# Performance work log

Measured on AMD Instinct MI355X. Metric: run time of the kernel, lower is better.

The kernel has to match this reference:

```python
"""One inference step of a 2-layer hybrid streaming encoder trunk (YOCO-style dual path).

Layer pattern (DEPTH=2): [HGRN2 gated linear recurrence + squared-ReLU MLP] then
[differential attention over ONE shared K/V + squared-ReLU MLP]. Sandwich RMSNorm around
every sub-layer. Chunk-causal streaming with CHUNK=64 frames.

Inputs:
  x_prompt   (BATCH, SEQ, D_MODEL)          first SEQ frames of BATCH new streams (pos 0..SEQ-1)
  x_sample   (DEC_BATCH, DEC_SEQ, D_MODEL)  next DEC_SEQ frames of DEC_BATCH running streams
  state_hgrn (N_A_LAYERS, DEC_BATCH, H_A, DK_A, DV_A)  carried HGRN2 matrix state per A layer
  cache_k    (DEC_BATCH, PAST_LEN, N_KV_B, 2*DH_B)     shared K rows (post-rotary, [k1|k2])
  cache_v    (DEC_BATCH, PAST_LEN, N_KV_B, 2*DH_B)     shared V rows
  + weights (see setup_inputs).
Outputs (tuple):
  y_prompt          (BATCH, SEQ, D_MODEL)
  y_sample          (DEC_BATCH, DEC_SEQ, D_MODEL)
  state_hgrn_prompt (N_A_LAYERS, BATCH, H_A, DK_A, DV_A)      final HGRN2 states of the prompt streams
  k_prompt          (BATCH, SEQ, N_KV_B, 2*DH_B)               shared K rows of the prompt frames
  v_prompt          (BATCH, SEQ, N_KV_B, 2*DH_B)               shared V rows of the prompt frames
  state_hgrn_sample (N_A_LAYERS, DEC_BATCH, H_A, DK_A, DV_A)  updated HGRN2 states
  k_sample          (DEC_BATCH, DEC_SEQ, N_KV_B, 2*DH_B)       new shared K rows
  v_sample          (DEC_BATCH, DEC_SEQ, N_KV_B, 2*DH_B)       new shared V rows
"""
import math
import jax, jax.numpy as jnp
from jax import lax

D_MODEL = 1024
BATCH = 2
SEQ = 16384
DEPTH = 2
DEC_BATCH = 32
DEC_SEQ = 64
PAST_LEN = 4096

CHUNK = 64
Q_BLOCK = 128
N_A_LAYERS = max(1, DEPTH // 2)
N_B_LAYERS = DEPTH - N_A_LAYERS
HGRN_EXPAND = 128
H_A = D_MODEL // HGRN_EXPAND
DK_A = HGRN_EXPAND
DV_A = D_MODEL // H_A
D_A = H_A * DK_A
H_B = 8
DH_B = D_MODEL // (2 * H_B)
N_KV_B = 4
G_B = H_B // N_KV_B
ROT_DIM = DH_B // 4
ROPE_THETA = 500000.0
LAMBDA_INIT_SCALE = 0.3
D_FF = 4 * D_MODEL
EPS = 1e-6


def rms_norm(x, gain):
    xf = x.astype(jnp.float32)
    y = xf * lax.rsqrt(jnp.mean(xf * xf, axis=-1, keepdims=True) + EPS)
    return (y * gain.astype(jnp.float32)).astype(x.dtype)


def squared_relu_mlp(h, w_up, w_down):
    u = jax.nn.relu(h @ w_up)
    return (u * u) @ w_down


def hgrn2_chunk_step(S, blk):
    """Per-token causal gated linear recurrence over one block of C frames.
    S (B,H,dk,dv); q,k,g (B,C,H,dk); v (B,C,H,dv); g = log forget gate."""
    q, k, v, g = blk
    C = q.shape[1]
    b = jnp.cumsum(g, axis=1)
    causal = jnp.tril(jnp.ones((C, C), dtype=bool))
    diff = b[:, :, None] - b[:, None, :]
    decay = jnp.where(causal[None, :, :, None, None], jnp.exp(jnp.minimum(diff, 0.0)), 0.0)
    scores = jnp.einsum('bthd,btshd,bshd->bhts', q, decay, k)
    o = (jnp.einsum('bhts,bshv->bthv', scores, v)
         + jnp.einsum('bthd,bhdv->bthv', q * jnp.exp(b), S))
    b_last = b[:, -1]
    S = (jnp.exp(b_last)[..., None] * S
         + jnp.einsum('bshd,bshv->bhdv', k * jnp.exp(b_last[:, None] - b), v))
    return S, o


def hgrn2_mixer(h, S0, w_in, lb, g_gain, w_out):
    """HGRN2: f = lb + (1-lb) sigmoid(W_f x), S_t = diag(f_t) S_{t-1} + (1-f_t) i_t^T, o_t = S_t^T q_t."""
    B, L, _ = h.shape
    q, f, i, gate = jnp.split(h @ w_in, 4, axis=-1)
    forget = lb + (1.0 - lb) * jax.nn.sigmoid(f.astype(jnp.float32))
    heads = lambda t, d: t.reshape(B, L, H_A, d)
    q = heads(jax.nn.silu(q.astype(jnp.float32)) * DK_A ** -0.5, DK_A)
    k = heads(1.0 - forget, DK_A)
    g = heads(jnp.log(forget), DK_A)
    v = heads(i.astype(jnp.float32), DV_A)
    C = min(CHUNK, L)
    n = L // C
    to_blocks = lambda t: t.reshape(B, n, C, H_A, t.shape[-1]).transpose(1, 0, 2, 3, 4)
    S, o = lax.scan(hgrn2_chunk_step, S0.astype(jnp.float32),
                    (to_blocks(q), to_blocks(k), to_blocks(v), to_blocks(g)))
    o = o.transpose(1, 0, 2, 3, 4).reshape(B, L, H_A, DV_A)
    o = rms_norm(o, g_gain) * jax.nn.silu(heads(gate, DV_A).astype(jnp.float32))
    return o.reshape(B, L, D_A).astype(h.dtype) @ w_out, S


def rope_partial(x, pos):
    """Rotary on the first ROT_DIM dims of each DH_B head half. x (B,L,H,2,DH_B), pos (L,)."""
    inv_freq = ROPE_THETA ** (-jnp.arange(0, ROT_DIM, 2, dtype=jnp.float32) / ROT_DIM)
    ang = pos.astype(jnp.float32)[:, None] * inv_freq[None, :]
    cos = jnp.cos(ang)[None, :, None, None, :]
    sin = jnp.sin(ang)[None, :, None, None, :]
    xr = x[..., :ROT_DIM].astype(jnp.float32)
    x1, x2 = xr[..., :ROT_DIM // 2], xr[..., ROT_DIM // 2:]
    rot = jnp.concatenate([x1 * cos - x2 * sin, x2 * cos + x1 * sin], axis=-1).astype(x.dtype)
    return jnp.concatenate([rot, x[..., ROT_DIM:]], axis=-1)


def shared_kv(h, norm_kv, w_kv, pos):
    B, L, _ = h.shape
    k, v = jnp.split(rms_norm(h, norm_kv) @ w_kv, 2, axis=-1)
    k = rope_partial(k.reshape(B, L, N_KV_B, 2, DH_B), pos).reshape(B, L, N_KV_B, 2 * DH_B)
    v = v.reshape(B, L, N_KV_B, 2 * DH_B)
    return k, v


def diff_attention(h, k_all, v_all, q_pos, k_pos, w_q, lq1, lk1, lq2, lk2, sub_gain, w_out, lam_init):
    """Differential attention: (softmax(q1 k1^T) - lambda softmax(q2 k2^T)) V, block-causal chunk mask."""
    B, L, _ = h.shape
    Lk = k_all.shape[1]
    q = rope_partial((h @ w_q).reshape(B, L, H_B, 2, DH_B), q_pos)
    lam = (jnp.exp(jnp.sum(lq1.astype(jnp.float32) * lk1.astype(jnp.float32)))
           - jnp.exp(jnp.sum(lq2.astype(jnp.float32) * lk2.astype(jnp.float32))) + lam_init)
    k = k_all.reshape(B, Lk, N_KV_B, 2, DH_B)
    v = v_all.astype(jnp.float32)
    k_chunk = k_pos // CHUNK
    QB = min(Q_BLOCK, L)
    nb = L // QB
    q_blocks = q.reshape(B, nb, QB, N_KV_B, G_B, 2, DH_B).transpose(1, 0, 2, 3, 4, 5, 6)
    qc_blocks = (q_pos // CHUNK).reshape(nb, QB)

    def block(args):
        qb, qc = args
        s = jnp.einsum('bqkgmd,bskmd->bkgmqs', qb, k,
                       preferred_element_type=jnp.float32) * DH_B ** -0.5
        mask = k_chunk[None, :] <= qc[:, None]
        p = jax.nn.softmax(jnp.where(mask, s, -jnp.inf), axis=-1)
        a = p[:, :, :, 0] - lam * p[:, :, :, 1]
        return jnp.einsum('bkgqs,bskv->bqkgv', a, v)

    o = lax.map(block, (q_blocks, qc_blocks))
    o = o.transpose(1, 0, 2, 3, 4, 5).reshape(B, L, H_B, 2 * DH_B)
    o = rms_norm(o, sub_gain) * (1.0 - lam_init)
    return o.reshape(B, L, H_B * 2 * DH_B).astype(h.dtype) @ w_out


def setup_inputs(seed: int = 0) -> dict:
    key = jax.random.key(seed)
    ks = iter(jax.random.split(key, 32))
    nrm = lambda shape, scale: jax.random.normal(next(ks), shape, jnp.float32) * scale
    gain = lambda shape: 1.0 + nrm(shape, 0.02)
    return {
        "x_prompt": nrm((BATCH, SEQ, D_MODEL), 1.0),
        "x_sample": nrm((DEC_BATCH, DEC_SEQ, D_MODEL), 1.0),
        "state_hgrn": nrm((N_A_LAYERS, DEC_BATCH, H_A, DK_A, DV_A), 0.5),
        "cache_k": nrm((DEC_BATCH, PAST_LEN, N_KV_B, 2 * DH_B), 1.0),
        "cache_v": nrm((DEC_BATCH, PAST_LEN, N_KV_B, 2 * DH_B), 1.0),
        "norm_mix_pre": gain((DEPTH, D_MODEL)),
        "norm_mix_post": gain((DEPTH, D_MODEL)),
        "norm_mlp_pre": gain((DEPTH, D_MODEL)),
        "norm_mlp_post": gain((DEPTH, D_MODEL)),
        "w_up": nrm((DEPTH, D_MODEL, D_FF), D_MODEL ** -0.5),
        "w_down": nrm((DEPTH, D_FF, D_MODEL), D_FF ** -0.5),
        "w_in_a": nrm((N_A_LAYERS, D_MODEL, 4 * D_A), D_MODEL ** -0.5),
        "lb_logits": nrm((DEPTH, D_A), 0.5),
        "gnorm_a": gain((N_A_LAYERS, DV_A)),
        "w_out_a": nrm((N_A_LAYERS, D_A, D_MODEL), D_A ** -0.5),
        "norm_kv": gain((D_MODEL,)),
        "w_kv": nrm((D_MODEL, 2 * N_KV_B * 2 * DH_B), D_MODEL ** -0.5),
        "w_q_b": nrm((N_B_LAYERS, D_MODEL, H_B * 2 * DH_B), D_MODEL ** -0.5),
        "lam_q1": nrm((N_B_LAYERS, DH_B), 0.1),
        "lam_k1": nrm((N_B_LAYERS, DH_B), 0.1),
        "lam_q2": nrm((N_B_LAYERS, DH_B), 0.1),
        "lam_k2": nrm((N_B_LAYERS, DH_B), 0.1),
        "subln_b": gain((N_B_LAYERS, 2 * DH_B)),
        "w_out_b": nrm((N_B_LAYERS, H_B * 2 * DH_B, D_MODEL), (H_B * 2 * DH_B) ** -0.5),
    }


def reference(x_prompt, x_sample, state_hgrn, cache_k, cache_v,
              norm_mix_pre, norm_mix_post, norm_mlp_pre, norm_mlp_post, w_up, w_down,
              w_in_a, lb_logits, gnorm_a, w_out_a, norm_kv, w_kv,
              w_q_b, lam_q1, lam_k1, lam_q2, lam_k2, subln_b, w_out_b):
    lb_all = jnp.cumsum(jax.nn.softmax(lb_logits.astype(jnp.float32), axis=0), axis=0)

    def trunk(x, S0, past_k, past_v):
        B, L, _ = x.shape
        pos0 = 0 if past_k is None else past_k.shape[1]
        pos = pos0 + jnp.arange(L, dtype=jnp.int32)
        h = x
        states = []
        k_new = v_new = k_all = v_all = k_pos = None
        for l in range(DEPTH):
            u = rms_norm(h, norm_mix_pre[l])
            if l < N_A_LAYERS:
                mix, S = hgrn2_mixer(u, S0[l], w_in_a[l], lb_all[l], gnorm_a[l], w_out_a[l])
                states.append(S)
            else:
                j = l - N_A_LAYERS
                if j == 0:
                    k_new, v_new = shared_kv(h, norm_kv, w_kv, pos)
                    if past_k is None:
                        k_all, v_all = k_new, v_new
                    else:
                        k_all = jnp.concatenate([past_k.astype(k_new.dtype), k_new], axis=1)
                        v_all = jnp.concatenate([past_v.astype(v_new.dtype), v_new], axis=1)
                    k_pos = jnp.arange(k_all.shape[1], dtype=jnp.int32)
                lam_init = 0.8 - 0.6 * math.exp(-LAMBDA_INIT_SCALE * l)
                mix = diff_attention(u, k_all, v_all, pos, k_pos, w_q_b[j], lam_q1[j], lam_k1[j],
                                     lam_q2[j], lam_k2[j], subln_b[j], w_out_b[j], lam_init)
            h = h + rms_norm(mix, norm_mix_post[l])
            h = h + rms_norm(squared_relu_mlp(rms_norm(h, norm_mlp_pre[l]), w_up[l], w_down[l]),
                             norm_mlp_post[l])
        return h, jnp.stack(states), k_new, v_new

    S0_prompt = jnp.zeros((N_A_LAYERS, x_prompt.shape[0], H_A, DK_A, DV_A), jnp.float32)
    y_prompt, state_hgrn_prompt, k_prompt, v_prompt = trunk(x_prompt, S0_prompt, None, None)
    y_sample, state_hgrn_sample, k_sample, v_sample = trunk(x_sample, state_hgrn, cache_k, cache_v)
    return (y_prompt, y_sample, state_hgrn_prompt, k_prompt, v_prompt,
            state_hgrn_sample, k_sample, v_sample)
```

## Files before the change

### kernel.hip

```cpp
#include <hip/hip_runtime.h>
#include <hip/hip_cooperative_groups.h>
#include <cstdio>
#include <cstdint>
namespace cg = cooperative_groups;

namespace pg8 {
#define PG8_LAS __attribute__((address_space(3)))
typedef unsigned short bf16_t;
typedef short bf16x8 __attribute__((ext_vector_type(8)));
typedef float f32x4 __attribute__((ext_vector_type(4)));
typedef unsigned u32x4 __attribute__((ext_vector_type(4)));
constexpr int BM = 256, BK = 64, HALF = 128, HTB = HALF * BK * 2  , STAGE_BYTES = 8 * HTB, NXCD = 8, WGM = 8;

__host__ __device__ __forceinline__ int lds_byte(int r, int c) { const int st = (r >> 4) * 2 + (c >> 5), rr = r & 15, cc = c & 31, ob = rr * 64 + cc * 2; return st * 1024 + (ob ^ (((ob >> 9) & 1) << 5)); }
__host__ __device__ __forceinline__ void stage_rc(int b, int& R, int& C) { const int st = b / 1024, sb = b % 1024, swz = sb ^ (((sb >> 9) & 1) << 5); R = (st >> 1) * 16 + swz / 64; C = (st & 1) * 32 + (swz % 64) / 2; }
__host__ __device__ __forceinline__ int perm32(int rho) { const int n = rho >> 4, i = rho & 15; return 8 * (i >> 2) + 4 * n + (i & 3); }

struct Unit { int pm, pn, ko; };
struct Gemm { const bf16_t* A; const bf16_t* Bt; int M, N, K, ld; };

struct StaticOrder {
    int nM, nN, nwg, G, c;
    __host__ __device__ void init(int M, int N, int G_, int c_) { nM = M / BM; nN = N / BM; nwg = nM * nN; G = G_; c = c_; }
    __host__ __device__ bool next(int i, Unit& u) const {
// ... 395 lines not shown
        } else {
            const f32x4* pp = (const f32x4*)((const float*)(ws + WS_QB) + (size_t)(m - MP) * 1024) + lane;
#pragma unroll
            for (int j = 0; j < 4; ++j) { f32x4 a = pp[64 * j];
#pragma unroll
                for (int ks = 1; ks < 8; ++ks) a = a + pp[(size_t)ks * 2048 * 256 + 64 * j];
                mv[j] = a; }
        }
#pragma unroll
        for (int j = 0; j < 4; ++j) s += (mv[j].x * mv[j].x + mv[j].y * mv[j].y) + (mv[j].z * mv[j].z + mv[j].w * mv[j].w);
        s = wave_sum(s);
        const float r1 = rsqrtf(s * (1.f / 1024.f) + EPS);
#pragma unroll
        for (int j = 0; j < 4; ++j) hv[j] = hv[j] + mv[j] * r1 * gp[j];
        if (LAST) {
#pragma unroll
            for (int j = 0; j < 4; ++j) ((f32x4*)(Y + (size_t)m * 1024))[lane + 64 * j] = hv[j];
        } else {
            u32x2 w[4]; float s2 = 0.f;
#pragma unroll
            for (int j = 0; j < 4; ++j) { w[j].x = pk2(hv[j].x, hv[j].y); w[j].y = pk2(hv[j].z, hv[j].w);
                const float a = bflo(w[j].x), b = bfhi(w[j].x), c = bflo(w[j].y), d = bfhi(w[j].y); s2 += (a * a + b * b) + (c * c + d * d); }
            s2 = wave_sum(s2);
            if (lane == 0) RINV[m] = rsqrtf(s2 * (1.f / 1024.f) + EPS);
            u32x2* o = (u32x2*)(XB + (size_t)m * 1024) + lane;
#pragma unroll
            for (int j = 0; j < 4; ++j) o[64 * j] = w[j];
        }
    }
}

DI void hgrn_a(const Params& p, ldsp lds, int tid, int lane, int wave) {
    unsigned char* ws = p.ws;
    const bf16_t* G = (const bf16_t*)(ws + WS_G); const bf16_t* VB = (const bf16_t*)(ws + WS_VB); bf16_t* UT = (bf16_t*)(ws + WS_UT); float* DEC = (float*)(ws + WS_DEC);
    LAS float* TOT = (LAS float*)(lds + 36864); LAS float* DECL = (LAS float*)(lds + 38912);
    const int d = tid & 127, tq = tid >> 7, r = lane & 31, h = lane >> 5;
    float gv[16]; unsigned short vv[16];
#define HA_LOAD(u_) do { const int cg_ = (u_) >> 3, hh_ = (u_) & 7; const size_t o_ = (size_t)(cg_ * 64 + 16 * tq) * 1024 + hh_ * 128 + d; \
        _Pragma("unroll") for (int i = 0; i < 16; ++i) { gv[i] = bf2f(G[o_ + (size_t)i * 1024]); vv[i] = VB[o_ + (size_t)i * 1024]; } } while (0)
    int unit = blockIdx.x;
    if (unit < NCHUNK * 8) HA_LOAD(unit);
    for (; unit < NCHUNK * 8; unit += gridDim.x) {
        const int cgi = unit >> 3, hh = unit & 7;
        float bl[16], kk[16];
        { float c = 0.f;
#pragma unroll
          for (int i = 0; i < 16; ++i) { kk[i] = 1.f - __expf(gv[i]); c += gv[i]; bl[i] = c; }
          TOT[tq * 128 + d] = c; }
        { u32x4 x0, x1;
          x0.x = vv[0] | ((unsigned)vv[1] << 16); x0.y = vv[2] | ((unsigned)vv[3] << 16); x0.z = vv[4] | ((unsigned)vv[5] << 16); x0.w = vv[6] | ((unsigned)vv[7] << 16);
          x1.x = vv[8] | ((unsigned)vv[9] << 16); x1.y = vv[10] | ((unsigned)vv[11] << 16); x1.z = vv[12] | ((unsigned)vv[13] << 16); x1.w = vv[14] | ((unsigned)vv[15] << 16);
          *(LAS u32x4*)(lds + 18432 + d * 144 + tq * 32) = x0; *(LAS u32x4*)(lds + 18432 + d * 144 + tq * 32 + 16) = x1; }
        if (unit + (int)gridDim.x < NCHUNK * 8) HA_LOAD(unit + (int)gridDim.x);
        __syncthreads();
        float off = 0.f, blast = 0.f;
#pragma unroll
        for (int j = 0; j < 4; ++j) { const float t = TOT[j * 128 + d]; blast += t; if (j < tq) off += t; }
        { u32x4 w0, w1; float e[16];
#pragma unroll
          for (int i = 0; i < 16; ++i) e[i] = kk[i] * __expf(blast - (bl[i] + off));
          w0.x = pk2(e[0], e[1]); w0.y = pk2(e[2], e[3]); w0.z = pk2(e[4], e[5]); w0.w = pk2(e[6], e[7]); w1.x = pk2(e[8], e[9]); w1.y = pk2(e[10], e[11]); w1.z = pk2(e[12], e[13]); w1.w = pk2(e[14], e[15]);
          *(LAS u32x4*)(lds + d * 144 + tq * 32) = w0; *(LAS u32x4*)(lds + d * 144 + tq * 32 + 16) = w1; }
        if (tq == 0) { const float dc = __expf(blast); DECL[d] = dc; DEC[(size_t)(cgi * 8 + hh) * 128 + d] = dc; }
        __syncthreads();
        const int bm = wave >> 1;
#pragma unroll
        for (int q = 0; q < 2; ++q) {
            const int bn = 2 * (wave & 1) + q;
            f32x16 acc = zero16();
#pragma unroll
            for (int ks = 0; ks < 4; ++ks) {
                const bf16x8 a = *(const LAS bf16x8*)(lds + 18432 + (32 * bm + r) * 144 + (16 * ks + 8 * h) * 2);
                const bf16x8 b = *(const LAS bf16x8*)(lds + (32 * bn + r) * 144 + (16 * ks + 8 * h) * 2);
                acc = mfma32(a, b, acc);
            }
            if (cgi < NCHP) {
                bf16_t* up = UT + ((size_t)(cgi * 8 + hh) * 128) * 128 + 32 * bn + r;
#pragma unroll
                for (int reg = 0; reg < 16; ++reg) up[(size_t)(32 * bm + crow(reg, h)) * 128] = f2bf(acc[reg]);
            } else {
                const int bs = cgi - NCHP; const int dk = 32 * bn + r; const float dc = DECL[dk];
                const size_t base = ((size_t)(bs * 8 + hh) * 128 + dk) * 128;
#pragma unroll
                for (int g4 = 0; g4 < 4; ++g4) { const int dv0 = 32 * bm + 8 * g4 + 4 * h;
                    const f32x4 s0 = *(const f32x4*)(p.in[I_STATE] + base + dv0);
                    f32x4 o; o.x = dc * s0.x + acc[4 * g4]; o.y = dc * s0.y + acc[4 * g4 + 1]; o.z = dc * s0.z + acc[4 * g4 + 2]; o.w = dc * s0.w + acc[4 * g4 + 3];
                    *(f32x4*)(p.out + O_SS + base + dv0) = o; }
            }
        }
        __syncthreads();
    }
#undef HA_LOAD
}
DI void hgrn_scan(const Params& p, int tid) {
    unsigned char* ws = p.ws;
    const bf16_t* UT = (const bf16_t*)(ws + WS_UT); const float* DEC = (const float*)(ws + WS_DEC); bf16_t* ST = (bf16_t*)(p.out + O_KP);
    for (int e2 = blockIdx.x * 512 + tid; e2 < 2 * 8 * 128 * 64; e2 += gridDim.x * 512) {
        const int bh = e2 >> 13, rem = e2 & 8191, dv = rem >> 6, dk2 = (rem & 63) * 2, b = bh >> 3, hh = bh & 7;
        f32x2 S = {0.f, 0.f};
#pragma unroll 8
        for (int c = 0; c < 256; ++c) {
            const int cgi = b * 256 + c; const size_t base = ((size_t)(cgi * 8 + hh) * 128 + dv) * 128 + dk2;
            const unsigned uw = *(const unsigned*)(UT + base); const f32x2 u = {bflo(uw), bfhi(uw)}; const f32x2 dc = *(const f32x2*)(DEC + (size_t)(cgi * 8 + hh) * 128 + dk2);
            *(unsigned*)(ST + base) = pk2(S.x, S.y);
            S = dc * S + u;
        }
        float* o = p.out + O_SP + ((size_t)(b * 8 + hh) * 128 + dk2) * 128 + dv;
        o[0] = S.x; o[128] = S.y;
    }
}
DI void hgrn_c(const Params& p, ldsp lds, int tid, int lane, int wave) {
    unsigned char* ws = p.ws;
    const bf16_t* G = (const bf16_t*)(ws + WS_G); const bf16_t* VB = (const bf16_t*)(ws + WS_VB); const bf16_t* QB = (const bf16_t*)(ws + WS_QB); const bf16_t* GATE = (const bf16_t*)(ws + WS_GATE);
    const bf16_t* ST = (const bf16_t*)(p.out + O_KP); bf16_t* OB = (bf16_t*)(ws + WS_OB); const float* gn = p.in[I_GNORM];
    LAS float* TOT = (LAS float*)(lds + 105472); LAS float* RED = (LAS float*)(lds + 107520);
    LAS bf16_t* QT = (LAS bf16_t*)(lds); LAS bf16_t* KT = (LAS bf16_t*)(lds + 17408); LAS bf16_t* QH = (LAS bf16_t*)(lds + 34816); LAS bf16_t* STl = (LAS bf16_t*)(lds + 70656);
    const int d = tid & 127, tq = tid >> 7, r = lane & 31, h = lane >> 5;
    const int dvb = wave & 3, tb = wave >> 2;
    float gv[16]; unsigned short vv[16], qq[16]; u32x4 stg[4];
#define HC_LOAD(u_) do { const int cg_ = (u_) >> 3, hh_ = (u_) & 7; const size_t o_ = (size_t)(cg_ * 64 + 16 * tq) * 1024 + hh_ * 128 + d; \
        _Pragma("unroll") for (int i = 0; i < 16; ++i) { gv[i] = bf2f(G[o_ + (size_t)i * 1024]); vv[i] = VB[o_ + (size_t)i * 1024]; qq[i] = QB[o_ + (size_t)i * 1024]; } \
        if (cg_ < NCHP) { const bf16_t* sp_ = ST + (size_t)(cg_ * 8 + hh_) * 16384; \
            _Pragma("unroll") for (int i = 0; i < 4; ++i) { const int idx_ = tid + 512 * i; stg[i] = *(const u32x4*)(sp_ + (idx_ >> 4) * 128 + (idx_ & 15) * 8); } } } while (0)
    int unit = blockIdx.x;
    if (unit < NCHUNK * 8) HC_LOAD(unit);
    for (; unit < NCHUNK * 8; unit += gridDim.x) {
        const int cgi = unit >> 3, hh = unit & 7, row0 = cgi * 64;
        const size_t orow = (size_t)(row0 + 32 * tb + r) * 1024 + hh * 128;
        u32x2 gt[4];
#pragma unroll
        for (int g4 = 0; g4 < 4; ++g4) gt[g4] = *(const u32x2*)(GATE + orow + 32 * dvb + 8 * g4 + 4 * h);
        float bl[16];
        { float c = 0.f;
#pragma unroll
          for (int i = 0; i < 16; ++i) { c += gv[i]; bl[i] = c; }
          TOT[tq * 128 + d] = c; }
        if (cgi < NCHP) {
#pragma unroll
            for (int i = 0; i < 4; ++i) { const int idx = tid + 512 * i, dv = idx >> 4, c8 = idx & 15; *(LAS u32x4*)(lds + 70656 + dv * 272 + c8 * 16) = stg[i]; }
        } else {
            const float* sp = p.in[I_STATE] + (size_t)((cgi - NCHP) * 8 + hh) * 16384;
#pragma unroll 8
            for (int i = 0; i < 32; ++i) { const int e = tid + 512 * i, dk = e >> 7, dv = e & 127; STl[dv * 136 + dk] = f2bf(sp[e]); }
        }
        __syncthreads();
        { float off = 0.f;
#pragma unroll
          for (int j = 0; j < 4; ++j) { const float t = TOT[j * 128 + d]; if (j < tq) off += t; }
          const float bmid = TOT[d] + TOT[128 + d];
#pragma unroll
          for (int i = 0; i < 16; ++i) { const int t = 16 * tq + i; const float bt = bl[i] + off, kk = 1.f - __expf(gv[i]), qv = bf2f(qq[i]);
              QT[t * 136 + d] = f2bf(qv * __expf(bt - bmid)); KT[t * 136 + d] = f2bf(kk * __expf(bmid - bt)); QH[t * 136 + d] = f2bf(qv * __expf(bt)); }
          u32x4 x0, x1;
          x0.x = vv[0] | ((unsigned)vv[1] << 16); x0.y = vv[2] | ((unsigned)vv[3] << 16); x0.z = vv[4] | ((unsigned)vv[5] << 16); x0.w = vv[6] | ((unsigned)vv[7] << 16);
          x1.x = vv[8] | ((unsigned)vv[9] << 16); x1.y = vv[10] | ((unsigned)vv[11] << 16); x1.z = vv[12] | ((unsigned)vv[13] << 16); x1.w = vv[14] | ((unsigned)vv[15] << 16);
          *(LAS u32x4*)(lds + 52224 + d * 144 + tq * 32) = x0; *(LAS u32x4*)(lds + 52224 + d * 144 + tq * 32 + 16) = x1; }
        if (unit + (int)gridDim.x < NCHUNK * 8) HC_LOAD(unit + (int)gridDim.x);
        __syncthreads();
        f32x16 o = zero16();
        for (int sb = 0; sb <= tb; ++sb) {
            f32x16 sc = zero16();
#pragma unroll
            for (int ks = 0; ks < 8; ++ks) {
                const bf16x8 a = *(const LAS bf16x8*)(lds + 17408 + (32 * sb + r) * 272 + (16 * ks + 8 * h) * 2);
                const bf16x8 b = *(const LAS bf16x8*)(lds + (32 * tb + r) * 272 + (16 * ks + 8 * h) * 2);
                sc = mfma32(a, b, sc);
            }
            if (sb == tb) {
#pragma unroll
                for (int reg = 0; reg < 16; ++reg) if (crow(reg, h) > r) sc[reg] = 0.f;
            }
#pragma unroll
            for (int s2 = 0; s2 < 2; ++s2) {
                const int kb = 32 * sb + 16 * s2 + 4 * h;
                const s16x4 lo = *(const LAS s16x4*)(lds + 52224 + (32 * dvb + r) * 144 + kb * 2);
                const s16x4 hi = *(const LAS s16x4*)(lds + 52224 + (32 * dvb + r) * 144 + (kb + 8) * 2);
                const bf16x8 a = (bf16x8){lo[0], lo[1], lo[2], lo[3], hi[0], hi[1], hi[2], hi[3]};
                o = mfma32(a, pack8(sc, s2), o);
            }
        }
#pragma unroll
        for (int ks = 0; ks < 8; ++ks) {
            const bf16x8 a = *(const LAS bf16x8*)(lds + 70656 + (32 * dvb + r) * 272 + (16 * ks + 8 * h) * 2);
            const bf16x8 b = *(const LAS bf16x8*)(lds + 34816 + (32 * tb + r) * 272 + (16 * ks + 8 * h) * 2);
            o = mfma32(a, b, o);
        }
        float ssq = 0.f;
#pragma unroll
        for (int reg = 0; reg < 16; ++reg) ssq += o[reg] * o[reg];
        ssq += __shfl_xor(ssq, 32);
        if (h == 0) RED[(tb * 4 + dvb) * 32 + r] = ssq;
        __syncthreads();
        const float tot = (RED[(tb * 4 + 0) * 32 + r] + RED[(tb * 4 + 1) * 32 + r]) + (RED[(tb * 4 + 2) * 32 + r] + RED[(tb * 4 + 3) * 32 + r]);
        const float rn = rsqrtf(tot * (1.f / 128.f) + EPS);
#pragma unroll
        for (int g4 = 0; g4 < 4; ++g4) { const int dv0 = 32 * dvb + 8 * g4 + 4 * h;
            const f32x4 gg = *(const f32x4*)(gn + dv0);
            u32x2 w; w.x = pk2(o[4 * g4] * rn * gg.x * bflo(gt[g4].x), o[4 * g4 + 1] * rn * gg.y * bfhi(gt[g4].x)); w.y = pk2(o[4 * g4 + 2] * rn * gg.z * bflo(gt[g4].y), o[4 * g4 + 3] * rn * gg.w * bfhi(gt[g4].y));
            *(u32x2*)(OB + orow + dv0) = w; }
        __syncthreads();
    }
#undef HC_LOAD
}

constexpr int A_KB0 = 0, A_KBS = 17408, A_VB0 = 34816, A_VBS = 20480, A_ITEM = 76800;
DI void a_ld_bf(u32x4& a, u32x4& b, const bf16_t* T, int rowbase, int kvh, int tid) {
    const int k0 = tid >> 4, c8 = tid & 15;
    a = *(const u32x4*)(T + (size_t)(rowbase + k0) * 512 + kvh * 128 + c8 * 8); b = *(const u32x4*)(T + (size_t)(rowbase + 32 + k0) * 512 + kvh * 128 + c8 * 8);
}
DI void a_st_bf(ldsp buf, int stride, const u32x4& a, const u32x4& b, int tid) {
    const int k0 = tid >> 4, c8 = tid & 15;
    *(LAS u32x4*)(buf + k0 * stride + c8 * 16) = a; *(LAS u32x4*)(buf + (32 + k0) * stride + c8 * 16) = b;
}
DI void a_ld_f32(u32x4 (&st)[4], const float* C, int ctile, int tid) {
    const int k0 = tid >> 5, c4 = tid & 31;
#pragma unroll
    for (int i = 0; i < 4; ++i) st[i] = *(const u32x4*)(C + (size_t)(ctile * 64 + 16 * i + k0) * 512 + c4 * 4);
}
DI void a_st_f32(ldsp buf, int stride, const u32x4 (&st)[4], int tid) {
    const int k0 = tid >> 5, c4 = tid & 31;
#pragma unroll
    for (int i = 0; i < 4; ++i) { u32x2 w; w.x = pk2(__uint_as_float(st[i].x), __uint_as_float(st[i].y)); w.y = pk2(__uint_as_float(st[i].z), __uint_as_float(st[i].w));
        *(LAS u32x2*)(buf + (16 * i + k0) * stride + c4 * 8) = w; }
}
DI void a_qk(f32x16& p0, f32x16& p1, ldsp kb, int koff, const bf16x8 (&qr)[4]) {
    const f32x16 z = zero16();
#pragma unroll
    for (int d0 = 0; d0 < 4; ++d0) {
        const bf16x8 a0 = *(const LAS bf16x8*)(kb + koff + d0 * 32);
        const bf16x8 a1 = *(const LAS bf16x8*)(kb + koff + 32 * 272 + d0 * 32);
        p0 = mfma32(a0, qr[d0], d0 ? p0 : z); p1 = mfma32(a1, qr[d0], d0 ? p1 : z);
    }
}
// ... 327 lines not shown
    DI void done(const Unit&) const {}
};
DI void run_gemm_mix(ldsp lds, unsigned char* ws, const bf16_t* A, const bf16_t* Bt, int K) {
    { pg8::Gemm g{A, Bt, MP, 1024, K, K}; pg8::StaticOrder S; S.init(MP, 1024, (int)gridDim.x, (int)blockIdx.x); EpiMix E{ws};
      pg8::gemm_phase<EpiMix, pg8::StaticOrder, true, true>(lds, g, S, E); }
    { pg8::Gemm g{A, Bt, M, 1024, K / 8, K}; SplitSchedK S{(int)gridDim.x, (int)blockIdx.x, K / 8}; EpiPart E{(float*)(ws + WS_QB), K / 8};
      pg8::gemm_phase<EpiPart, SplitSchedK, false, true>(lds, g, S, E); }
}
template <class Epi> DI void run_gemm(ldsp lds, const bf16_t* A, const bf16_t* Bt, int N, int K, const Epi& E) {
    pg8::Gemm g{A, Bt, M, N, K, K}; pg8::StaticOrder S; S.init(M, N, (int)gridDim.x, (int)blockIdx.x);
    pg8::gemm_phase<Epi, pg8::StaticOrder, true, true>(lds, g, S, E);
}
#ifndef MK_LAST_PHASE
#define MK_LAST_PHASE 99
#endif
__global__ void __launch_bounds__(512, 2) yoco_fwd(Params p) {
    extern __shared__ __attribute__((aligned(16))) unsigned char lds_raw[];
    cg::grid_group grid = cg::this_grid();
    ldsp lds = (ldsp)lds_raw;
    const int tid = threadIdx.x, lane = tid & 63, wave = __builtin_amdgcn_readfirstlane(tid >> 6);
    unsigned char* ws = p.ws;
    float* RINV = (float*)(ws + WS_RINV); bf16_t* XB = (bf16_t*)(ws + WS_XB); bf16_t* MIXB = (bf16_t*)(ws + WS_MIXB); bf16_t* OB = (bf16_t*)(ws + WS_OB); bf16_t* HB = (bf16_t*)(ws + WS_HB);
#define SEAM(k) xcd_barrier(bar)
#define PH(k) ((p.mask >> (k)) & 1u)
    volatile LAS unsigned* xst = (volatile LAS unsigned*)(lds + 147200);
    if (tid < 2) xst[tid] = 0u;
    phase0(p, lds, tid, lane, wave, PH(0));
    grid.sync();
    XcdBarrier bar = xcd_barrier_post((unsigned*)(ws + WS_CTL) + 4096, xst);
    if (PH(1)) { EpiIn E{ws, p.in[I_LB]}; run_gemm(lds, XB, (const bf16_t*)(ws + WS_WIN), 4096, 1024, E); }
    SEAM(1);
    if (PH(2)) hgrn_a(p, lds, tid, lane, wave);
    SEAM(2);
    if (PH(3)) hgrn_scan(p, tid);
    SEAM(3);
    if (PH(4)) hgrn_c(p, lds, tid, lane, wave);
    SEAM(4);
    if (PH(5)) run_gemm_mix(lds, ws, OB, (const bf16_t*)(ws + WS_WOA), 1024);
    SEAM(5);
    if (PH(6)) thin_phase<false, false>(p, p.in[I_NMIXPOST], lane, wave);
    SEAM(6);
    if (PH(7)) { EpiUp E{ws}; run_gemm(lds, XB, (const bf16_t*)(ws + WS_WUP0), 4096, 1024, E); }
    SEAM(7);
    if (PH(8)) run_gemm_mix(lds, ws, HB, (const bf16_t*)(ws + WS_WDN0), 4096);
    SEAM(8);
    if (PH(9)) thin_phase<false, false>(p, p.in[I_NMLPPOST], lane, wave);
    SEAM(9);
    if (PH(10)) { EpiKvq E{ws, p.out}; run_gemm(lds, XB, (const bf16_t*)(ws + WS_WKVQ), 2048, 1024, E); }
    SEAM(10);
    if (PH(11)) attn_phase(p, lds, tid, lane, wave);
    SEAM(11);
    if (PH(12)) run_gemm_mix(lds, ws, OB, (const bf16_t*)(ws + WS_WOB), 1024);
    SEAM(12);
    if (PH(13)) thin_phase<false, false>(p, p.in[I_NMIXPOST] + 1024, lane, wave);
    SEAM(13);
    if (PH(14)) { EpiUp E{ws}; run_gemm(lds, XB, (const bf16_t*)(ws + WS_WUP1), 4096, 1024, E); }
    SEAM(14);
    if (PH(15)) run_gemm_mix(lds, ws, HB, (const bf16_t*)(ws + WS_WDN1), 4096);
    SEAM(15);
    if (PH(16)) thin_phase<false, true>(p, p.in[I_NMLPPOST] + 1024, lane, wave);
#undef PH
#undef SEAM
}
}

extern "C" void kernel_launch(void* const* d_in, const int* in_sizes, int n_in, void* d_out, int out_size, void* d_ws, size_t ws_size, hipStream_t stream) {
    static int grid = 0;
    if (grid == 0) {
// ... 21 lines not shown
```

Measured before the change: 4.292 ms.

## Replace per-chunk HGRN scan with run-level summaries and in-register state recurrence

The three-step HGRN path (per-chunk outer products, a global 256-step serial scan, then output) becomes two steps. First, each block accumulates the state contribution of a run of 16 chunks in registers and writes one fp32 summary per run. The output step then rebuilds its starting state from the earlier runs and carries the state through its chunks in registers, so one grid barrier and the bf16 per-chunk state round-trip through global memory are gone. In exchange, parallelism in the output step is limited to 512 runs, and later runs pay a serial prefix combine over up to 15 summaries.

After: 4.246 ms. Within noise of the previous version (-1.1%).

```diff
diff --git a/kernel.hip b/kernel.hip
--- a/kernel.hip
+++ b/kernel.hip
@@ -451,173 +451,187 @@
 
 DI void hgrn_a(const Params& p, ldsp lds, int tid, int lane, int wave) {
     unsigned char* ws = p.ws;
-    const bf16_t* G = (const bf16_t*)(ws + WS_G); const bf16_t* VB = (const bf16_t*)(ws + WS_VB); bf16_t* UT = (bf16_t*)(ws + WS_UT); float* DEC = (float*)(ws + WS_DEC);
+    const bf16_t* G = (const bf16_t*)(ws + WS_G); const bf16_t* VB = (const bf16_t*)(ws + WS_VB); float* RU = (float*)(ws + WS_UT); float* RD = (float*)(ws + WS_DEC);
     LAS float* TOT = (LAS float*)(lds + 36864); LAS float* DECL = (LAS float*)(lds + 38912);
-    const int d = tid & 127, tq = tid >> 7, r = lane & 31, h = lane >> 5;
+    const int d = tid & 127, tq = tid >> 7, r = lane & 31, h = lane >> 5, bm = wave >> 1;
     float gv[16]; unsigned short vv[16];
 #define HA_LOAD(u_) do { const int cg_ = (u_) >> 3, hh_ = (u_) & 7; const size_t o_ = (size_t)(cg_ * 64 + 16 * tq) * 1024 + hh_ * 128 + d; \
         _Pragma("unroll") for (int i = 0; i < 16; ++i) { gv[i] = bf2f(G[o_ + (size_t)i * 1024]); vv[i] = VB[o_ + (size_t)i * 1024]; } } while (0)
-    int unit = blockIdx.x;
-    if (unit < NCHUNK * 8) HA_LOAD(unit);
-    for (; unit < NCHUNK * 8; unit += gridDim.x) {
-        const int cgi = unit >> 3, hh = unit & 7;
-        float bl[16], kk[16];
-        { float c = 0.f;
-#pragma unroll
-          for (int i = 0; i < 16; ++i) { kk[i] = 1.f - __expf(gv[i]); c += gv[i]; bl[i] = c; }
-          TOT[tq * 128 + d] = c; }
-        { u32x4 x0, x1;
-          x0.x = vv[0] | ((unsigned)vv[1] << 16); x0.y = vv[2] | ((unsigned)vv[3] << 16); x0.z = vv[4] | ((unsigned)vv[5] << 16); x0.w = vv[6] | ((unsigned)vv[7] << 16);
-          x1.x = vv[8] | ((unsigned)vv[9] << 16); x1.y = vv[10] | ((unsigned)vv[11] << 16); x1.z = vv[12] | ((unsigned)vv[13] << 16); x1.w = vv[14] | ((unsigned)vv[15] << 16);
-          *(LAS u32x4*)(lds + 18432 + d * 144 + tq * 32) = x0; *(LAS u32x4*)(lds + 18432 + d * 144 + tq * 32 + 16) = x1; }
-        if (unit + (int)gridDim.x < NCHUNK * 8) HA_LOAD(unit + (int)gridDim.x);
-        __syncthreads();
-        float off = 0.f, blast = 0.f;
-#pragma unroll
-        for (int j = 0; j < 4; ++j) { const float t = TOT[j * 128 + d]; blast += t; if (j < tq) off += t; }
-        { u32x4 w0, w1; float e[16];
-#pragma unroll
-          for (int i = 0; i < 16; ++i) e[i] = kk[i] * __expf(blast - (bl[i] + off));
-          w0.x = pk2(e[0], e[1]); w0.y = pk2(e[2], e[3]); w0.z = pk2(e[4], e[5]); w0.w = pk2(e[6], e[7]); w1.x = pk2(e[8], e[9]); w1.y = pk2(e[10], e[11]); w1.z = pk2(e[12], e[13]); w1.w = pk2(e[14], e[15]);
-          *(LAS u32x4*)(lds + d * 144 + tq * 32) = w0; *(LAS u32x4*)(lds + d * 144 + tq * 32 + 16) = w1; }
-        if (tq == 0) { const float dc = __expf(blast); DECL[d] = dc; DEC[(size_t)(cgi * 8 + hh) * 128 + d] = dc; }
-        __syncthreads();
-        const int bm = wave >> 1;
-#pragma unroll
-        for (int q = 0; q < 2; ++q) {
-            const int bn = 2 * (wave & 1) + q;
-            f32x16 acc = zero16();
-#pragma unroll
-            for (int ks = 0; ks < 4; ++ks) {
-                const bf16x8 a = *(const LAS bf16x8*)(lds + 18432 + (32 * bm + r) * 144 + (16 * ks + 8 * h) * 2);
-                const bf16x8 b = *(const LAS bf16x8*)(lds + (32 * bn + r) * 144 + (16 * ks + 8 * h) * 2);
-                acc = mfma32(a, b, acc);
-            }
-            if (cgi < NCHP) {
-                bf16_t* up = UT + ((size_t)(cgi * 8 + hh) * 128) * 128 + 32 * bn + r;
-#pragma unroll
-                for (int reg = 0; reg < 16; ++reg) up[(size_t)(32 * bm + crow(reg, h)) * 128] = f2bf(acc[reg]);
-            } else {
-                const int bs = cgi - NCHP; const int dk = 32 * bn + r; const float dc = DECL[dk];
-                const size_t base = ((size_t)(bs * 8 + hh) * 128 + dk) * 128;
-#pragma unroll
-                for (int g4 = 0; g4 < 4; ++g4) { const int dv0 = 32 * bm + 8 * g4 + 4 * h;
-                    const f32x4 s0 = *(const f32x4*)(p.in[I_STATE] + base + dv0);
-                    f32x4 o; o.x = dc * s0.x + acc[4 * g4]; o.y = dc * s0.y + acc[4 * g4 + 1]; o.z = dc * s0.z + acc[4 * g4 + 2]; o.w = dc * s0.w + acc[4 * g4 + 3];
-                    *(f32x4*)(p.out + O_SS + base + dv0) = o; }
-            }
-        }
-        __syncthreads();
+    for (int run = blockIdx.x; run < 256; run += gridDim.x) {
+        const int bh = run >> 4, rr = run & 15, hh = bh & 7, cg0 = (bh >> 3) * 256 + rr * 16;
+        f32x16 S[2]; S[0] = zero16(); S[1] = zero16(); float bsum = 0.f;
+        HA_LOAD(cg0 * 8 + hh);
+        for (int ci = 0; ci < 16; ++ci) {
+            const int cgi = cg0 + ci;
+            float bl[16], kk[16];
+            { float c = 0.f;
+#pragma unroll
+              for (int i = 0; i < 16; ++i) { kk[i] = 1.f - __expf(gv[i]); c += gv[i]; bl[i] = c; }
+              TOT[tq * 128 + d] = c; }
+            { u32x4 x0, x1;
+              x0.x = vv[0] | ((unsigned)vv[1] << 16); x0.y = vv[2] | ((unsigned)vv[3] << 16); x0.z = vv[4] | ((unsigned)vv[5] << 16); x0.w = vv[6] | ((unsigned)vv[7] << 16);
+              x1.x = vv[8] | ((unsigned)vv[9] << 16); x1.y = vv[10] | ((unsigned)vv[11] << 16); x1.z = vv[12] | ((unsigned)vv[13] << 16); x1.w = vv[14] | ((unsigned)vv[15] << 16);
+              *(LAS u32x4*)(lds + 18432 + d * 144 + tq * 32) = x0; *(LAS u32x4*)(lds + 18432 + d * 144 + tq * 32 + 16) = x1; }
+            if (ci + 1 < 16) HA_LOAD((cgi + 1) * 8 + hh);
+            __syncthreads();
+            float off = 0.f, blast = 0.f;
+#pragma unroll
+            for (int j = 0; j < 4; ++j) { const float t = TOT[j * 128 + d]; blast += t; if (j < tq) off += t; }
+            { u32x4 w0, w1; float e[16];
+#pragma unroll
+              for (int i = 0; i < 16; ++i) e[i] = kk[i] * __expf(blast - (bl[i] + off));
+              w0.x = pk2(e[0], e[1]); w0.y = pk2(e[2], e[3]); w0.z = pk2(e[4], e[5]); w0.w = pk2(e[6], e[7]); w1.x = pk2(e[8], e[9]); w1.y = pk2(e[10], e[11]); w1.z = pk2(e[12], e[13]); w1.w = pk2(e[14], e[15]);
+              *(LAS u32x4*)(lds + d * 144 + tq * 32) = w0; *(LAS u32x4*)(lds + d * 144 + tq * 32 + 16) = w1; }
+            if (tq == 0) { DECL[d] = __expf(blast); bsum += blast; }
+            __syncthreads();
+#pragma unroll
+            for (int q = 0; q < 2; ++q) {
+                const int bn = 2 * (wave & 1) + q; const float dc = DECL[32 * bn + r];
+                f32x16 acc = S[q] * dc;
+#pragma unroll
+                for (int ks = 0; ks < 4; ++ks) {
+                    const bf16x8 a = *(const LAS bf16x8*)(lds + 18432 + (32 * bm + r) * 144 + (16 * ks + 8 * h) * 2);
+                    const bf16x8 b = *(const LAS bf16x8*)(lds + (32 * bn + r) * 144 + (16 * ks + 8 * h) * 2);
+                    acc = mfma32(a, b, acc);
+                }
+                S[q] = acc;
+            }
+            __syncthreads();
+        }
+#pragma unroll
+        for (int q = 0; q < 2; ++q) { const int bn = 2 * (wave & 1) + q; float* up = RU + ((size_t)run * 128) * 128 + 32 * bn + r;
+#pragma unroll
+            for (int reg = 0; reg < 16; ++reg) up[(size_t)(32 * bm + crow(reg, h)) * 128] = S[q][reg]; }
+        if (tq == 0) RD[run * 128 + d] = __expf(bsum);
     }
 #undef HA_LOAD
-}
-DI void hgrn_scan(const Params& p, int tid) {
-    unsigned char* ws = p.ws;
-    const bf16_t* UT = (const bf16_t*)(ws + WS_UT); const float* DEC = (const float*)(ws + WS_DEC); bf16_t* ST = (bf16_t*)(p.out + O_KP);
-    for (int e2 = blockIdx.x * 512 + tid; e2 < 2 * 8 * 128 * 64; e2 += gridDim.x * 512) {
-        const int bh = e2 >> 13, rem = e2 & 8191, dv = rem >> 6, dk2 = (rem & 63) * 2, b = bh >> 3, hh = bh & 7;
-        f32x2 S = {0.f, 0.f};
-#pragma unroll 8
-        for (int c = 0; c < 256; ++c) {
-            const int cgi = b * 256 + c; const size_t base = ((size_t)(cgi * 8 + hh) * 128 + dv) * 128 + dk2;
-            const unsigned uw = *(const unsigned*)(UT + base); const f32x2 u = {bflo(uw), bfhi(uw)}; const f32x2 dc = *(const f32x2*)(DEC + (size_t)(cgi * 8 + hh) * 128 + dk2);
-            *(unsigned*)(ST + base) = pk2(S.x, S.y);
-            S = dc * S + u;
-        }
-        float* o = p.out + O_SP + ((size_t)(b * 8 + hh) * 128 + dk2) * 128 + dv;
-        o[0] = S.x; o[128] = S.y;
-    }
 }
 DI void hgrn_c(const Params& p, ldsp lds, int tid, int lane, int wave) {
     unsigned char* ws = p.ws;
     const bf16_t* G = (const bf16_t*)(ws + WS_G); const bf16_t* VB = (const bf16_t*)(ws + WS_VB); const bf16_t* QB = (const bf16_t*)(ws + WS_QB); const bf16_t* GATE = (const bf16_t*)(ws + WS_GATE);
-    const bf16_t* ST = (const bf16_t*)(p.out + O_KP); bf16_t* OB = (bf16_t*)(ws + WS_OB); const float* gn = p.in[I_GNORM];
-    LAS float* TOT = (LAS float*)(lds + 105472); LAS float* RED = (LAS float*)(lds + 107520);
+    const float* RU = (const float*)(ws + WS_UT); const float* RD = (const float*)(ws + WS_DEC); bf16_t* OB = (bf16_t*)(ws + WS_OB); const float* gn = p.in[I_GNORM];
+    LAS float* TOT = (LAS float*)(lds + 105472); LAS float* RED = (LAS float*)(lds + 107520); LAS float* DECL = (LAS float*)(lds + 126976);
     LAS bf16_t* QT = (LAS bf16_t*)(lds); LAS bf16_t* KT = (LAS bf16_t*)(lds + 17408); LAS bf16_t* QH = (LAS bf16_t*)(lds + 34816); LAS bf16_t* STl = (LAS bf16_t*)(lds + 70656);
     const int d = tid & 127, tq = tid >> 7, r = lane & 31, h = lane >> 5;
-    const int dvb = wave & 3, tb = wave >> 2;
-    float gv[16]; unsigned short vv[16], qq[16]; u32x4 stg[4];
+    const int dvb = wave & 3, tb = wave >> 2, bm = wave >> 1;
+    float gv[16]; unsigned short vv[16], qq[16];
 #define HC_LOAD(u_) do { const int cg_ = (u_) >> 3, hh_ = (u_) & 7; const size_t o_ = (size_t)(cg_ * 64 + 16 * tq) * 1024 + hh_ * 128 + d; \
-        _Pragma("unroll") for (int i = 0; i < 16; ++i) { gv[i] = bf2f(G[o_ + (size_t)i * 1024]); vv[i] = VB[o_ + (size_t)i * 1024]; qq[i] = QB[o_ + (size_t)i * 1024]; } \
-        if (cg_ < NCHP) { const bf16_t* sp_ = ST + (size_t)(cg_ * 8 + hh_) * 16384; \
-            _Pragma("unroll") for (int i = 0; i < 4; ++i) { const int idx_ = tid + 512 * i; stg[i] = *(const u32x4*)(sp_ + (idx_ >> 4) * 128 + (idx_ & 15) * 8); } } } while (0)
-    int unit = blockIdx.x;
-    if (unit < NCHUNK * 8) HC_LOAD(unit);
-    for (; unit < NCHUNK * 8; unit += gridDim.x) {
-        const int cgi = unit >> 3, hh = unit & 7, row0 = cgi * 64;
-        const size_t orow = (size_t)(row0 + 32 * tb + r) * 1024 + hh * 128;
-        u32x2 gt[4];
-#pragma unroll
-        for (int g4 = 0; g4 < 4; ++g4) gt[g4] = *(const u32x2*)(GATE + orow + 32 * dvb + 8 * g4 + 4 * h);
-        float bl[16];
-        { float c = 0.f;
-#pragma unroll
-          for (int i = 0; i < 16; ++i) { c += gv[i]; bl[i] = c; }
-          TOT[tq * 128 + d] = c; }
-        if (cgi < NCHP) {
-#pragma unroll
-            for (int i = 0; i < 4; ++i) { const int idx = tid + 512 * i, dv = idx >> 4, c8 = idx & 15; *(LAS u32x4*)(lds + 70656 + dv * 272 + c8 * 16) = stg[i]; }
+        _Pragma("unroll") for (int i = 0; i < 16; ++i) { gv[i] = bf2f(G[o_ + (size_t)i * 1024]); vv[i] = VB[o_ + (size_t)i * 1024]; qq[i] = QB[o_ + (size_t)i * 1024]; } } while (0)
+    for (int run = blockIdx.x; run < 512; run += gridDim.x) {
+        const bool smp = run >= 256;
+        int hh, cg0, nch, sidx, rr = 0;
+        if (!smp) { const int bh = run >> 4; rr = run & 15; hh = bh & 7; cg0 = (bh >> 3) * 256 + rr * 16; nch = 16; sidx = bh; }
+        else { const int bs = (run - 256) >> 3; hh = run & 7; cg0 = NCHP + bs; nch = 1; sidx = bs * 8 + hh; }
+        HC_LOAD(cg0 * 8 + hh);
+        f32x16 S[2];
+        if (smp) {
+#pragma unroll
+            for (int q = 0; q < 2; ++q) { const int dk = 32 * (2 * (wave & 1) + q) + r; const float* sp = p.in[I_STATE] + ((size_t)sidx * 128 + dk) * 128;
+#pragma unroll
+                for (int g4 = 0; g4 < 4; ++g4) { const f32x4 v = *(const f32x4*)(sp + 32 * bm + 8 * g4 + 4 * h); S[q][4 * g4] = v.x; S[q][4 * g4 + 1] = v.y; S[q][4 * g4 + 2] = v.z; S[q][4 * g4 + 3] = v.w; } }
         } else {
-            const float* sp = p.in[I_STATE] + (size_t)((cgi - NCHP) * 8 + hh) * 16384;
-#pragma unroll 8
-            for (int i = 0; i < 32; ++i) { const int e = tid + 512 * i, dk = e >> 7, dv = e & 127; STl[dv * 136 + dk] = f2bf(sp[e]); }
-        }
-        __syncthreads();
-        { float off = 0.f;
-#pragma unroll
-          for (int j = 0; j < 4; ++j) { const float t = TOT[j * 128 + d]; if (j < tq) off += t; }
-          const float bmid = TOT[d] + TOT[128 + d];
-#pragma unroll
-          for (int i = 0; i < 16; ++i) { const int t = 16 * tq + i; const float bt = bl[i] + off, kk = 1.f - __expf(gv[i]), qv = bf2f(qq[i]);
-              QT[t * 136 + d] = f2bf(qv * __expf(bt - bmid)); KT[t * 136 + d] = f2bf(kk * __expf(bmid - bt)); QH[t * 136 + d] = f2bf(qv * __expf(bt)); }
-          u32x4 x0, x1;
-          x0.x = vv[0] | ((unsigned)vv[1] << 16); x0.y = vv[2] | ((unsigned)vv[3] << 16); x0.z = vv[4] | ((unsigned)vv[5] << 16); x0.w = vv[6] | ((unsigned)vv[7] << 16);
-          x1.x = vv[8] | ((unsigned)vv[9] << 16); x1.y = vv[10] | ((unsigned)vv[11] << 16); x1.z = vv[12] | ((unsigned)vv[13] << 16); x1.w = vv[14] | ((unsigned)vv[15] << 16);
-          *(LAS u32x4*)(lds + 52224 + d * 144 + tq * 32) = x0; *(LAS u32x4*)(lds + 52224 + d * 144 + tq * 32 + 16) = x1; }
-        if (unit + (int)gridDim.x < NCHUNK * 8) HC_LOAD(unit + (int)gridDim.x);
-        __syncthreads();
-        f32x16 o = zero16();
-        for (int sb = 0; sb <= tb; ++sb) {
-            f32x16 sc = zero16();
+            S[0] = zero16(); S[1] = zero16();
+            for (int j = 0; j < rr; ++j) { const int rj = (run & ~15) + j;
+#pragma unroll
+                for (int q = 0; q < 2; ++q) { const int dk = 32 * (2 * (wave & 1) + q) + r; const float dc = RD[rj * 128 + dk]; const float* up = RU + ((size_t)rj * 128) * 128 + dk;
+#pragma unroll
+                    for (int reg = 0; reg < 16; ++reg) S[q][reg] = dc * S[q][reg] + up[(size_t)(32 * bm + crow(reg, h)) * 128]; } }
+        }
+        for (int ci = 0; ci < nch; ++ci) {
+            const int cgi = cg0 + ci, row0 = cgi * 64;
+            const size_t orow = (size_t)(row0 + 32 * tb + r) * 1024 + hh * 128;
+            u32x2 gt[4];
+#pragma unroll
+            for (int g4 = 0; g4 < 4; ++g4) gt[g4] = *(const u32x2*)(GATE + orow + 32 * dvb + 8 * g4 + 4 * h);
+            float bl[16];
+            { float c = 0.f;
+#pragma unroll
+              for (int i = 0; i < 16; ++i) { c += gv[i]; bl[i] = c; }
+              TOT[tq * 128 + d] = c; }
+#pragma unroll
+            for (int q = 0; q < 2; ++q) { const int dk = 32 * (2 * (wave & 1) + q) + r;
+#pragma unroll
+                for (int reg = 0; reg < 16; ++reg) STl[(32 * bm + crow(reg, h)) * 136 + dk] = f2bf(S[q][reg]); }
+            __syncthreads();
+            { float off = 0.f, blast = 0.f;
+#pragma unroll
+              for (int j = 0; j < 4; ++j) { const float t = TOT[j * 128 + d]; blast += t; if (j < tq) off += t; }
+              const float bmid = TOT[d] + TOT[128 + d]; float e[16];
+#pragma unroll
+              for (int i = 0; i < 16; ++i) { const int t = 16 * tq + i; const float bt = bl[i] + off, kk = 1.f - __expf(gv[i]), qv = bf2f(qq[i]);
+                  QT[t * 136 + d] = f2bf(qv * __expf(bt - bmid)); KT[t * 136 + d] = f2bf(kk * __expf(bmid - bt)); QH[t * 136 + d] = f2bf(qv * __expf(bt)); e[i] = kk * __expf(blast - bt); }
+              u32x4 w0, w1;
+              w0.x = pk2(e[0], e[1]); w0.y = pk2(e[2], e[3]); w0.z = pk2(e[4], e[5]); w0.w = pk2(e[6], e[7]); w1.x = pk2(e[8], e[9]); w1.y = pk2(e[10], e[11]); w1.z = pk2(e[12], e[13]); w1.w = pk2(e[14], e[15]);
+              *(LAS u32x4*)(lds + 108544 + d * 144 + tq * 32) = w0; *(LAS u32x4*)(lds + 108544 + d * 144 + tq * 32 + 16) = w1;
+              if (tq == 0) DECL[d] = __expf(blast);
+              u32x4 x0, x1;
+              x0.x = vv[0] | ((unsigned)vv[1] << 16); x0.y = vv[2] | ((unsigned)vv[3] << 16); x0.z = vv[4] | ((unsigned)vv[5] << 16); x0.w = vv[6] | ((unsigned)vv[7] << 16);
+              x1.x = vv[8] | ((unsigned)vv[9] << 16); x1.y = vv[10] | ((unsigned)vv[11] << 16); x1.z = vv[12] | ((unsigned)vv[13] << 16); x1.w = vv[14] | ((unsigned)vv[15] << 16);
+              *(LAS u32x4*)(lds + 52224 + d * 144 + tq * 32) = x0; *(LAS u32x4*)(lds + 52224 + d * 144 + tq * 32 + 16) = x1; }
+            if (ci + 1 < nch) HC_LOAD((cgi + 1) * 8 + hh);
+            __syncthreads();
+            f32x16 o = zero16();
+            for (int sb = 0; sb <= tb; ++sb) {
+                f32x16 sc = zero16();
+#pragma unroll
+                for (int ks = 0; ks < 8; ++ks) {
+                    const bf16x8 a = *(const LAS bf16x8*)(lds + 17408 + (32 * sb + r) * 272 + (16 * ks + 8 * h) * 2);
+                    const bf16x8 b = *(const LAS bf16x8*)(lds + (32 * tb + r) * 272 + (16 * ks + 8 * h) * 2);
+                    sc = mfma32(a, b, sc);
+                }
+                if (sb == tb) {
+#pragma unroll
+                    for (int reg = 0; reg < 16; ++reg) if (crow(reg, h) > r) sc[reg] = 0.f;
+                }
+#pragma unroll
+                for (int s2 = 0; s2 < 2; ++s2) {
+                    const int kb = 32 * sb + 16 * s2 + 4 * h;
+                    const s16x4 lo = *(const LAS s16x4*)(lds + 52224 + (32 * dvb + r) * 144 + kb * 2);
+                    const s16x4 hi = *(const LAS s16x4*)(lds + 52224 + (32 * dvb + r) * 144 + (kb + 8) * 2);
+                    const bf16x8 a = (bf16x8){lo[0], lo[1], lo[2], lo[3], hi[0], hi[1], hi[2], hi[3]};
+                    o = mfma32(a, pack8(sc, s2), o);
+                }
+            }
 #pragma unroll
             for (int ks = 0; ks < 8; ++ks) {
-                const bf16x8 a = *(const LAS bf16x8*)(lds + 17408 + (32 * sb + r) * 272 + (16 * ks + 8 * h) * 2);
-                const bf16x8 b = *(const LAS bf16x8*)(lds + (32 * tb + r) * 272 + (16 * ks + 8 * h) * 2);
-                sc = mfma32(a, b, sc);
-            }
-            if (sb == tb) {
-#pragma unroll
-                for (int reg = 0; reg < 16; ++reg) if (crow(reg, h) > r) sc[reg] = 0.f;
-            }
-#pragma unroll
-            for (int s2 = 0; s2 < 2; ++s2) {
-                const int kb = 32 * sb + 16 * s2 + 4 * h;
-                const s16x4 lo = *(const LAS s16x4*)(lds + 52224 + (32 * dvb + r) * 144 + kb * 2);
-                const s16x4 hi = *(const LAS s16x4*)(lds + 52224 + (32 * dvb + r) * 144 + (kb + 8) * 2);
-                const bf16x8 a = (bf16x8){lo[0], lo[1], lo[2], lo[3], hi[0], hi[1], hi[2], hi[3]};
-                o = mfma32(a, pack8(sc, s2), o);
-            }
-        }
-#pragma unroll
-        for (int ks = 0; ks < 8; ++ks) {
-            const bf16x8 a = *(const LAS bf16x8*)(lds + 70656 + (32 * dvb + r) * 272 + (16 * ks + 8 * h) * 2);
-            const bf16x8 b = *(const LAS bf16x8*)(lds + 34816 + (32 * tb + r) * 272 + (16 * ks + 8 * h) * 2);
-            o = mfma32(a, b, o);
-        }
-        float ssq = 0.f;
-#pragma unroll
-        for (int reg = 0; reg < 16; ++reg) ssq += o[reg] * o[reg];
-        ssq += __shfl_xor(ssq, 32);
-        if (h == 0) RED[(tb * 4 + dvb) * 32 + r] = ssq;
-        __syncthreads();
-        const float tot = (RED[(tb * 4 + 0) * 32 + r] + RED[(tb * 4 + 1) * 32 + r]) + (RED[(tb * 4 + 2) * 32 + r] + RED[(tb * 4 + 3) * 32 + r]);
-        const float rn = rsqrtf(tot * (1.f / 128.f) + EPS);
-#pragma unroll
-        for (int g4 = 0; g4 < 4; ++g4) { const int dv0 = 32 * dvb + 8 * g4 + 4 * h;
-            const f32x4 gg = *(const f32x4*)(gn + dv0);
-            u32x2 w; w.x = pk2(o[4 * g4] * rn * gg.x * bflo(gt[g4].x), o[4 * g4 + 1] * rn * gg.y * bfhi(gt[g4].x)); w.y = pk2(o[4 * g4 + 2] * rn * gg.z * bflo(gt[g4].y), o[4 * g4 + 3] * rn * gg.w * bfhi(gt[g4].y));
-            *(u32x2*)(OB + orow + dv0) = w; }
-        __syncthreads();
+                const bf16x8 a = *(const LAS bf16x8*)(lds + 70656 + (32 * dvb + r) * 272 + (16 * ks + 8 * h) * 2);
+                const bf16x8 b = *(const LAS bf16x8*)(lds + 34816 + (32 * tb + r) * 272 + (16 * ks + 8 * h) * 2);
+                o = mfma32(a, b, o);
+            }
+#pragma unroll
+            for (int q = 0; q < 2; ++q) {
+                const int bn = 2 * (wave & 1) + q; const float dc = DECL[32 * bn + r];
+                f32x16 acc = S[q] * dc;
+#pragma unroll
+                for (int ks = 0; ks < 4; ++ks) {
+                    const bf16x8 a = *(const LAS bf16x8*)(lds + 52224 + (32 * bm + r) * 144 + (16 * ks + 8 * h) * 2);
+                    const bf16x8 b = *(const LAS bf16x8*)(lds + 108544 + (32 * bn + r) * 144 + (16 * ks + 8 * h) * 2);
+                    acc = mfma32(a, b, acc);
+                }
+                S[q] = acc;
+            }
+            float ssq = 0.f;
+#pragma unroll
+            for (int reg = 0; reg < 16; ++reg) ssq += o[reg] * o[reg];
+            ssq += __shfl_xor(ssq, 32);
+            if (h == 0) RED[(tb * 4 + dvb) * 32 + r] = ssq;
+            __syncthreads();
+            const float tot = (RED[(tb * 4 + 0) * 32 + r] + RED[(tb * 4 + 1) * 32 + r]) + (RED[(tb * 4 + 2) * 32 + r] + RED[(tb * 4 + 3) * 32 + r]);
+            const float rn = rsqrtf(tot * (1.f / 128.f) + EPS);
+#pragma unroll
+            for (int g4 = 0; g4 < 4; ++g4) { const int dv0 = 32 * dvb + 8 * g4 + 4 * h;
+                const f32x4 gg = *(const f32x4*)(gn + dv0);
+                u32x2 w; w.x = pk2(o[4 * g4] * rn * gg.x * bflo(gt[g4].x), o[4 * g4 + 1] * rn * gg.y * bfhi(gt[g4].x)); w.y = pk2(o[4 * g4 + 2] * rn * gg.z * bflo(gt[g4].y), o[4 * g4 + 3] * rn * gg.w * bfhi(gt[g4].y));
+                *(u32x2*)(OB + orow + dv0) = w; }
+            __syncthreads();
+        }
+        if (smp || rr == 15) {
+            float* so = p.out + (smp ? O_SS : O_SP) + (size_t)sidx * 16384;
+#pragma unroll
+            for (int q = 0; q < 2; ++q) { const int dk = 32 * (2 * (wave & 1) + q) + r;
+#pragma unroll
+                for (int g4 = 0; g4 < 4; ++g4) *(f32x4*)(so + (size_t)dk * 128 + 32 * bm + 8 * g4 + 4 * h) = (f32x4){S[q][4 * g4], S[q][4 * g4 + 1], S[q][4 * g4 + 2], S[q][4 * g4 + 3]}; }
+        }
     }
 #undef HC_LOAD
 }
@@ -1011,8 +1025,6 @@
     SEAM(1);
     if (PH(2)) hgrn_a(p, lds, tid, lane, wave);
     SEAM(2);
-    if (PH(3)) hgrn_scan(p, tid);
-    SEAM(3);
     if (PH(4)) hgrn_c(p, lds, tid, lane, wave);
     SEAM(4);
     if (PH(5)) run_gemm_mix(lds, ws, OB, (const bf16_t*)(ws + WS_WOA), 1024);
```
